# Kernel tuning notes

Hardware: AMD Instinct MI355X
Metric: run time of the kernel (lower is better)

Reference implementation:

```python
import math
import jax
import jax.numpy as jnp
from jax import lax
import numpy as np

D_MODEL = 1024
BATCH = 32
SEQ = 2048
DEPTH = 2

CHUNK = 64
Q_BLOCK = 128
ROPE_THETA = 10000.0
NORM_EPS = 1e-6

DA_HEADS = 4
DA_QK_DIM = 64
DA_V_DIM = 2 * DA_QK_DIM
DA_WIDTH = DA_HEADS * DA_V_DIM

HG_HEADS = 4
HG_DIM = 128
HG_WIDTH = HG_HEADS * HG_DIM

RW_HEADS = 8
RW_DIM = 64
RW_WIDTH = RW_HEADS * RW_DIM
RW_DECAY_LORA = 64
RW_A_LORA = 64
RW_V_LORA = 32
RW_GATE_LORA = 128
RW_GN_EPS = 64e-5
RW_COLS = (RW_WIDTH, RW_WIDTH, RW_WIDTH, RW_DECAY_LORA, RW_A_LORA, RW_GATE_LORA)
RW_SHIFT_WIDTH = sum(RW_COLS)
RW_SPLIT_IDX = tuple(np.cumsum(RW_COLS)[:-1].tolist())

N_BRANCHES = 3
FFN_HIDDEN = -(-8 * D_MODEL // (3 * 256)) * 256
ADA_WIDTH = 6 * D_MODEL

COL_SIZES = (
    2 * DA_HEADS * DA_QK_DIM, 2 * DA_HEADS * DA_QK_DIM, DA_WIDTH,
    HG_WIDTH, HG_WIDTH, HG_WIDTH, HG_WIDTH,
    RW_SHIFT_WIDTH,
    N_BRANCHES * D_MODEL,
)
IN_COLS = sum(COL_SIZES)
SPLIT_IDX = tuple(np.cumsum(COL_SIZES)[:-1].tolist())


def rms_norm(x, w, eps=NORM_EPS):
    xf = x.astype(jnp.float32)
    y = xf * lax.rsqrt(jnp.mean(xf * xf, axis=-1, keepdims=True) + eps)
    return (y * w.astype(jnp.float32)).astype(x.dtype)


def rope_tables(positions):
    inv_freq = ROPE_THETA ** (-jnp.arange(0, DA_QK_DIM, 2, dtype=jnp.float32) / DA_QK_DIM)
    ang = positions.astype(jnp.float32)[..., None] * inv_freq
    return jnp.cos(ang), jnp.sin(ang)


def apply_rope(x, cos, sin):
    cos = cos[:, :, None, None, :]
    sin = sin[:, :, None, None, :]
    x1, x2 = jnp.split(x, 2, axis=-1)
    return jnp.concatenate([x1 * cos - x2 * sin, x2 * cos + x1 * sin], axis=-1)


def diff_attention(q, k, v, cos, sin, lam_vecs, subln_w, layer_idx):
    Bn, Sn = q.shape[0], q.shape[1]
    q = apply_rope(q.reshape(Bn, Sn, DA_HEADS, 2, DA_QK_DIM).astype(jnp.float32), cos, sin) * (DA_QK_DIM ** -0.5)
    k = apply_rope(k.reshape(Bn, Sn, DA_HEADS, 2, DA_QK_DIM).astype(jnp.float32), cos, sin)
    v = v.reshape(Bn, Sn, DA_HEADS, DA_V_DIM).astype(jnp.float32)
    lam_init = 0.8 - 0.6 * math.exp(-0.3 * layer_idx)
    lv = lam_vecs.astype(jnp.float32)
    lam = jnp.exp(jnp.sum(lv[0] * lv[1])) - jnp.exp(jnp.sum(lv[2] * lv[3])) + lam_init
    outs = []
    for blk in range(Sn // Q_BLOCK):
        start = blk * Q_BLOCK
        end = start + Q_BLOCK
        s = jnp.einsum('bqhme,bkhme->bhmqk', q[:, start:end], k[:, :end])
        q_chunk = (start + jnp.arange(Q_BLOCK)) // CHUNK
        k_chunk = jnp.arange(end) // CHUNK
        allowed = k_chunk[None, :] <= q_chunk[:, None]
        p = jax.nn.softmax(jnp.where(allowed, s, -jnp.inf), axis=-1)
        pd = p[:, :, 0] - lam * p[:, :, 1]
        outs.append(jnp.einsum('bhqk,bkhd->bqhd', pd, v[:, :end]))
    o = jnp.concatenate(outs, axis=1)
    o = rms_norm(o, subln_w) * (1.0 - lam_init)
    return o.reshape(Bn, Sn, DA_WIDTH)


def hgrn2(f_pre, i_in, q_in, g_in, lb, norm_w):
    Bn, Sn = f_pre.shape[0], f_pre.shape[1]
    nc = Sn // CHUNK
    z = f_pre.astype(jnp.float32)
    lb = lb.astype(jnp.float32)
    log_f = jnp.logaddexp(jnp.log(lb), jnp.log1p(-lb) + jax.nn.log_sigmoid(z))
    key = (1.0 - lb) * jax.nn.sigmoid(-z)

    def to_chunks(t):
        return t.astype(jnp.float32).reshape(Bn, nc, CHUNK, HG_HEADS, HG_DIM).transpose(1, 0, 3, 2, 4)

    causal = jnp.tril(jnp.ones((CHUNK, CHUNK), dtype=bool))

    def chunk_step(state, inp):
        qc, kc, vc, lfc = inp
        b = jnp.cumsum(lfc, axis=2)
        rel = jnp.where(causal[:, :, None], b[:, :, :, None, :] - b[:, :, None, :, :], -jnp.inf)
        scores = jnp.einsum('bhqd,bhkd,bhqkd->bhqk', qc, kc, jnp.exp(rel))
        o_intra = jnp.einsum('bhqk,bhkv->bhqv', scores, vc)
        o_inter = jnp.einsum('bhqd,bhdv->bhqv', qc * jnp.exp(b), state)
        b_last = b[:, :, -1:, :]
        new_state = jnp.exp(b_last)[:, :, 0, :, None] * state + jnp.einsum(
            'bhkd,bhkv->bhdv', kc * jnp.exp(b_last - b), vc)
        return new_state, o_intra + o_inter

    s0 = jnp.zeros((Bn, HG_HEADS, HG_DIM, HG_DIM), jnp.float32)
    _, o = lax.scan(chunk_step, s0, (to_chunks(q_in), to_chunks(key), to_chunks(i_in), to_chunks(log_f)))
    o = o.transpose(1, 0, 3, 2, 4).reshape(Bn, Sn, HG_HEADS, HG_DIM)
    g = jax.nn.silu(g_in.astype(jnp.float32)).reshape(Bn, Sn, HG_HEADS, HG_DIM)
    return (rms_norm(o, norm_w) * g).reshape(Bn, Sn, HG_WIDTH)


def rwkv7(u, mu, w0, w2, a0, a2, g2, k_k, k_a, r_k, gn_w, gn_b, v_first, v_res):
    Bn, Sn = u.shape[0], u.shape[1]
    u = u.astype(jnp.float32)
    u_prev = jnp.pad(u, ((0, 0), (1, 0), (0, 0)))[:, :-1]
    u = u + (u_prev - u) * mu
    r, k, v, w_lo, a_lo, g_lo = jnp.split(u, RW_SPLIT_IDX, axis=-1)
    w = -jax.nn.softplus(-(w0 + jnp.tanh(w_lo) @ w2)) - 0.5
    decay = jnp.exp(-jnp.exp(w))
    a = jax.nn.sigmoid(a0 + a_lo @ a2)
    g = jax.nn.sigmoid(g_lo) @ g2
    if v_res is None:
        v_first = v
    else:
        v0, v1, v2 = v_res
        v = v + (v_first - v) * jax.nn.sigmoid(v0 + (v @ v1) @ v2)

    def heads(t):
        return t.reshape(Bn, Sn, RW_HEADS, RW_DIM)

    kk = heads(k * k_k)
    kk = kk * lax.rsqrt(jnp.maximum(jnp.sum(kk * kk, axis=-1, keepdims=True), 1e-24))
    k = k * (1.0 + (a - 1.0) * k_a)
    r_h, k_h, v_h, w_h, a_h = heads(r), heads(k), heads(v), heads(decay), heads(a)

    def step(state, inp):
        r_t, w_t, k_t, v_t, kk_t, a_t = inp
        sa = jnp.einsum('bhvk,bhk->bhv', state, -kk_t)
        state = (state * w_t[:, :, None, :] + sa[..., None] * (kk_t * a_t)[:, :, None, :]
                 + v_t[..., None] * k_t[:, :, None, :])
        return state, jnp.einsum('bhvk,bhk->bhv', state, r_t)

    s0 = jnp.zeros((Bn, RW_HEADS, RW_DIM, RW_DIM), jnp.float32)
    xs = tuple(t.transpose(1, 0, 2, 3) for t in (r_h, w_h, k_h, v_h, kk, a_h))
    _, o = lax.scan(step, s0, xs)
    o = o.transpose(1, 0, 2, 3)
    mean = jnp.mean(o, axis=-1, keepdims=True)
    var = jnp.mean(jnp.square(o - mean), axis=-1, keepdims=True)
    o = (o - mean) * lax.rsqrt(var + RW_GN_EPS) * gn_w.reshape(RW_HEADS, RW_DIM) + gn_b.reshape(RW_HEADS, RW_DIM)
    o = o + jnp.sum(r_h * k_h * r_k, axis=-1, keepdims=True) * v_h
    return o.reshape(Bn, Sn, RW_WIDTH) * g, v_first


def setup_inputs(seed: int = 0) -> dict:
    key = jax.random.key(seed)
    keys = jax.random.split(key, 40)
    counter = [0]

    def nk():
        counter[0] += 1
        return keys[counter[0] - 1]

    def normal(shape, scale):
        return jax.random.normal(nk(), shape, jnp.float32) * scale

    L, D = DEPTH, D_MODEL
    x = normal((BATCH, SEQ, D), 1.0)
    c = normal((BATCH, D), 1.0)
    offset = jax.random.randint(nk(), (BATCH, 1), 0, 1024, dtype=jnp.int32)
    positions = offset + jnp.arange(SEQ, dtype=jnp.int32)[None, :]
    return {
        "x": x,
        "c": c,
        "positions": positions,
        "ada_w": normal((L, D, ADA_WIDTH), 0.5 * D ** -0.5),
        "ada_b": normal((L, ADA_WIDTH), 0.01),
        "norm_mix_w": 1.0 + normal((L, D), 0.05),
        "norm_ffn_w": 1.0 + normal((L, D), 0.05),
        "w_in": normal((L, D, IN_COLS), D ** -0.5),
        "da_lambda": normal((L, 4, DA_QK_DIM), 0.1),
        "da_subln_w": 1.0 + normal((L, DA_V_DIM), 0.05),
        "hg_lb": normal((L, HG_WIDTH), 0.5),
        "hg_norm_w": 1.0 + normal((L, HG_DIM), 0.05),
        "rw_mu": jax.random.uniform(nk(), (L, RW_SHIFT_WIDTH), jnp.float32, 0.0, 1.0),
        "rw_w0": jax.random.uniform(nk(), (L, RW_WIDTH), jnp.float32, -6.0, -1.0),
        "rw_w2": normal((L, RW_DECAY_LORA, RW_WIDTH), RW_DECAY_LORA ** -0.5),
        "rw_a0": normal((L, RW_WIDTH), 0.1),
        "rw_a2": normal((L, RW_A_LORA, RW_WIDTH), RW_A_LORA ** -0.5),
        "rw_g2": normal((L, RW_GATE_LORA, RW_WIDTH), RW_GATE_LORA ** -0.5),
        "rw_k_k": 0.85 + normal((L, RW_WIDTH), 0.05),
        "rw_k_a": 1.0 + normal((L, RW_WIDTH), 0.05),
        "rw_r_k": normal((L, RW_HEADS, RW_DIM), 0.1),
        "rw_gn_w": 1.0 + normal((L, RW_WIDTH), 0.05),
        "rw_gn_b": normal((L, RW_WIDTH), 0.01),
        "rw_v0": normal((L - 1, RW_WIDTH), 0.1),
        "rw_v1": normal((L - 1, RW_WIDTH, RW_V_LORA), RW_WIDTH ** -0.5),
        "rw_v2": normal((L - 1, RW_V_LORA, RW_WIDTH), RW_V_LORA ** -0.5),
        "w_branch_a": normal((L, DA_WIDTH, D), DA_WIDTH ** -0.5),
        "w_branch_b": normal((L, HG_WIDTH, D), HG_WIDTH ** -0.5),
        "w_branch_c": normal((L, RW_WIDTH, D), RW_WIDTH ** -0.5),
        "w_out": normal((L, D, D), D ** -0.5),
        "ffn_w_in": normal((L, D, 2 * FFN_HIDDEN), D ** -0.5),
        "ffn_w_out": normal((L, FFN_HIDDEN, D), FFN_HIDDEN ** -0.5),
        "final_norm_w": 1.0 + normal((D,), 0.05),
    }


def reference(x, c, positions, ada_w, ada_b, norm_mix_w, norm_ffn_w, w_in, da_lambda, da_subln_w,
              hg_lb, hg_norm_w, rw_mu, rw_w0, rw_w2, rw_a0, rw_a2, rw_g2, rw_k_k, rw_k_a, rw_r_k,
              rw_gn_w, rw_gn_b, rw_v0, rw_v1, rw_v2, w_branch_a, w_branch_b, w_branch_c, w_out,
              ffn_w_in, ffn_w_out, final_norm_w):
    dt = x.dtype
    cos, sin = rope_tables(positions)
    lb_all = jnp.cumsum(jax.nn.softmax(hg_lb.astype(jnp.float32), axis=0), axis=0)
    lb_all = lb_all - lb_all[0]
    c_act = jax.nn.silu(c.astype(jnp.float32))
    v_first = None
    for l in range(DEPTH):
        ada = c_act @ ada_w[l].astype(jnp.float32) + ada_b[l].astype(jnp.float32)
        shift1, scale1, gate1, shift2, scale2, gate2 = [t[:, None, :] for t in jnp.split(ada, 6, axis=-1)]

        h = rms_norm(x, norm_mix_w[l]).astype(jnp.float32) * (1.0 + scale1) + shift1
        u = h.astype(dt) @ w_in[l]
        da_q, da_k, da_v, hg_f, hg_i, hg_q, hg_g, rw_u, gates = jnp.split(u, SPLIT_IDX, axis=-1)
        o_a = diff_attention(da_q, da_k, da_v, cos, sin, da_lambda[l], da_subln_w[l], l)
        o_b = hgrn2(hg_f, hg_i, hg_q, hg_g, lb_all[l], hg_norm_w[l])
        v_res = None if l == 0 else (rw_v0[l - 1], rw_v1[l - 1], rw_v2[l - 1])
        o_c, v_first = rwkv7(rw_u, rw_mu[l], rw_w0[l], rw_w2[l], rw_a0[l], rw_a2[l], rw_g2[l],
                             rw_k_k[l], rw_k_a[l], rw_r_k[l], rw_gn_w[l], rw_gn_b[l], v_first, v_res)
        g_a, g_b, g_c = jnp.split(jax.nn.sigmoid(gates.astype(jnp.float32)), N_BRANCHES, axis=-1)
        merged = g_a * (o_a @ w_branch_a[l]) + g_b * (o_b @ w_branch_b[l]) + g_c * (o_c @ w_branch_c[l])
        mix = merged.astype(dt) @ w_out[l]
        x = x + (gate1 * mix).astype(dt)

# ... rest of the reference not shown
```

## Files before the change

### kernel.hip

```cpp
#include <hip/hip_runtime.h>
#include <hip/hip_cooperative_groups.h>
#include <stdint.h>
#include <cstdio>
namespace cg = cooperative_groups;

typedef unsigned short bf16_t;
typedef short bf16x8 __attribute__((ext_vector_type(8)));
typedef float f32x4 __attribute__((ext_vector_type(4)));
typedef float f32x2 __attribute__((ext_vector_type(2)));
#define DEV __device__ __forceinline__
#define PHASE __device__ __forceinline__

#ifndef SINGLE_LAUNCH
#define SINGLE_LAUNCH 1
#endif

constexpr int T_TOK = 65536, DM = 1024, SEQ = 2048, US = 4864, ADAW = 6144, FFH = 2816;
constexpr size_t WIN = 0, WBA = 8650752, WBB = 9175040, WBC = 9699328, WOUT = 10223616, WFI = 11272192,
                 WFO = 17039360, WLAYER = 19922944;
constexpr int SMEM_BYTES = 80896;
constexpr int NPHASE = 20;

struct Params {
  const float* x; const float* c; const int* pos;
// ... 657 lines not shown
        ss = red16_sum(ss);
        if (fr == 0) red[(mt * 16 + fq * 4 + j) * 2 + (wave >> 1)] = ss;
      }
      __syncthreads();
#pragma unroll
      for (int j = 0; j < 4; ++j) {
        const int t = mt * 16 + fq * 4 + j;
        const float rstd = rsqrtf((red[t * 2] + red[t * 2 + 1]) * (1.f / 128.f) + 1e-6f);
        bf16_t* gp = p.u + (tok0 + t) * US + 2560 + h * 128 + nb * 16 + fr;
#pragma unroll
        for (int n = 0; n < 4; ++n) {
          const float g = bf2f(gp[n * 16]);
          gp[n * 16] = f2bf(oo[n][j] * rstd * nw[(nb + n) * 16 + fr] * (g * sigm(g)));
        }
      }
    }
    {
      bf16x8 af[2];
#pragma unroll
      for (int mm = 0; mm < 2; ++mm) af[mm] = *(const bf16x8*)(KT + (wave * 32 + mm * 16 + fr) * 40 + fq * 8);
#pragma unroll
      for (int n = 0; n < 8; ++n) {
        const bf16x8 bb = *(const bf16x8*)(VT + (n * 16 + fr) * 40 + fq * 8);
#pragma unroll
        for (int mm = 0; mm < 2; ++mm) S[mm][n] = MFMA(af[mm], bb, S[mm][n]);
      }
#pragma unroll
      for (int mm = 0; mm < 2; ++mm)
#pragma unroll
        for (int j = 0; j < 4; ++j) {
          const float e = __expf(blast[wave * 32 + mm * 16 + fq * 4 + j]);
#pragma unroll
          for (int n = 0; n < 8; ++n) S[mm][n][j] *= e;
        }
    }
  }
  __syncthreads();
}

DEV uint4 rw_act(const uint4 cur, const uint4 prv, const float* mul8, int mode) {
  const float4 m0 = *(const float4*)(mul8), m1 = *(const float4*)(mul8 + 4);
  const float mm[8] = {m0.x, m0.y, m0.z, m0.w, m1.x, m1.y, m1.z, m1.w};
  float a[8], b[8], o[8];
  UNPACK8(cur, a); UNPACK8(prv, b);
#pragma unroll
  for (int e = 0; e < 8; ++e) {
    float v = a[e] + (b[e] - a[e]) * mm[e];
    if (mode == 1) { const float t = __expf(-2.f * fabsf(v)); const float th = (1.f - t) / (1.f + t); v = (v >= 0.f) ? th : -th; }
    else if (mode == 2) v = sigm(v);
    o[e] = v;
  }
  return PACK8(o);
}
DEV bf16x8 rw_bfrag(const float* W, int k0, int col) {
  float o[8];
#pragma unroll
  for (int e = 0; e < 8; ++e) o[e] = W[(size_t)(k0 + e) * 512 + col];
  return as_frag(PACK8(o));
}

PHASE void rwkv_item(const Params& p, int l, int item, char* smem) {
  const int b = item >> 3, h = item & 7;
  const int tid = opaque_tid(), lane = tid & 63, wave = tid >> 6, fr = lane & 15, fq = lane >> 4;
  float* R = (float*)smem;
  float* K = R + 2048; float* KK = K + 2048; float* W = KK + 2048; float* BB = W + 2048;
  float* V = BB + 2048; float* G = V + 2048; float* O = G + 2048;
  float* cst = O + 2048;
  float* mul = cst + 512;
  bf16_t* rawL = (bf16_t*)smem;
  float* vloL = (float*)(smem + 17424);
  const float* mu = p.rw_mu + (size_t)l * 1792;
  const int hc_n = h * 64 + wave * 16 + fr;
  bf16x8 w2f[2], a2f[2], g2f[4], v2f;
#pragma unroll
  for (int ks = 0; ks < 2; ++ks) {
    w2f[ks] = rw_bfrag(p.rw_w2 + (size_t)l * 64 * 512, ks * 32 + fq * 8, hc_n);
    a2f[ks] = rw_bfrag(p.rw_a2 + (size_t)l * 64 * 512, ks * 32 + fq * 8, hc_n);
  }
#pragma unroll
  for (int ks = 0; ks < 4; ++ks) g2f[ks] = rw_bfrag(p.rw_g2 + (size_t)l * 128 * 512, ks * 32 + fq * 8, hc_n);
  v2f = w2f[0];
  if (l > 0) v2f = rw_bfrag(p.rw_v2, fq * 8, hc_n);
  const float w0c = p.rw_w0[l * 512 + hc_n], a0c = p.rw_a0[l * 512 + hc_n];
  const float v0c = (l > 0) ? p.rw_v0[hc_n] : 0.f;
  const int t_ = tid >> 3, n0 = (tid & 7) * 8;
  __syncthreads();
  if (tid < 64) {
    const int hc = h * 64 + tid;
    cst[tid] = p.rw_k_k[l * 512 + hc]; cst[64 + tid] = p.rw_k_a[l * 512 + hc]; cst[128 + tid] = p.rw_r_k[l * 512 + hc];
    cst[192 + tid] = p.rw_gn_w[l * 512 + hc]; cst[256 + tid] = p.rw_gn_b[l * 512 + hc];
    cst[320 + tid] = mu[hc]; cst[384 + tid] = mu[512 + hc]; cst[448 + tid] = mu[1024 + hc];
  }
  mul[tid] = mu[1536 + tid];
  const float* kkc = cst + n0; const float* kac = cst + 64 + n0; const float* rkc = cst + 128 + n0;
  const float* gnw = cst + 192 + n0; const float* gnb = cst + 256 + n0;
  const float* mur = cst + 320 + n0; const float* muk = cst + 384 + n0; const float* muv = cst + 448 + n0;
  const int kq = lane & 7, row0 = wave * 16 + (lane >> 3), row1 = row0 + 8;
  float S0[8], S1[8];
#pragma unroll
  for (int e = 0; e < 8; ++e) { S0[e] = 0.f; S1[e] = 0.f; }

  uint4 pl0, pl1, pl2, pl3, pl4, pcr, pck, pcv, ppr, ppk, ppv, pvf;
  float4 pvl;
#define RW_PREFETCH(ch_)                                                                                    \
  {                                                                                                         \
    const size_t tk0 = (size_t)b * SEQ + (size_t)(ch_) * 32;                                                 \
    const bf16_t* lb_ = p.u + (tk0 - 1) * US + 3072 + 1536 + (tid & 31) * 8;                                 \
    const int r0_ = tid >> 5;                                                                               \
    pl0 = make_uint4(0, 0, 0, 0); if (!((ch_) == 0 && r0_ == 0)) pl0 = *(const uint4*)(lb_ + (size_t)r0_ * US); \
    pl1 = *(const uint4*)(lb_ + (size_t)(r0_ + 8) * US);                                                     \
    pl2 = *(const uint4*)(lb_ + (size_t)(r0_ + 16) * US);                                                    \
    pl3 = *(const uint4*)(lb_ + (size_t)(r0_ + 24) * US);                                                    \
    pl4 = make_uint4(0, 0, 0, 0); if (tid < 32) pl4 = *(const uint4*)(lb_ + (size_t)32 * US);                \
    const bf16_t* cu_ = p.u + (tk0 + t_) * US + 3072 + h * 64 + n0;                                          \
    pcr = *(const uint4*)cu_; pck = *(const uint4*)(cu_ + 512); pcv = *(const uint4*)(cu_ + 1024);           \
    if ((ch_) == 0 && t_ == 0) { ppr = make_uint4(0, 0, 0, 0); ppk = ppr; ppv = ppr; }                        \
    else { ppr = *(const uint4*)(cu_ - US); ppk = *(const uint4*)(cu_ - US + 512); ppv = *(const uint4*)(cu_ - US + 1024); } \
    if (l > 0) {                                                                                            \
      pvl = *(const float4*)(p.vlo + (tk0 + (tid >> 3)) * 32 + (tid & 7) * 4);                               \
      pvf = *(const uint4*)(p.vfirst + (tk0 + t_) * 512 + h * 64 + n0);                                      \
    } else { pvl = make_float4(0.f, 0.f, 0.f, 0.f); pvf = make_uint4(0, 0, 0, 0); }                          \
  }
  RW_PREFETCH(0)

  for (int ch = 0; ch < 64; ++ch) {
    const size_t tok0 = (size_t)b * SEQ + (size_t)ch * 32;
    __syncthreads();
    {
      const int r0_ = tid >> 5, cc_ = (tid & 31) * 8;
      *(uint4*)(rawL + r0_ * 264 + cc_) = pl0;
      *(uint4*)(rawL + (r0_ + 8) * 264 + cc_) = pl1;
      *(uint4*)(rawL + (r0_ + 16) * 264 + cc_) = pl2;
      *(uint4*)(rawL + (r0_ + 24) * 264 + cc_) = pl3;
      if (tid < 32) *(uint4*)(rawL + 32 * 264 + cc_) = pl4;
      *(float4*)(vloL + (tid >> 3) * 36 + (tid & 7) * 4) = pvl;
    }
    __syncthreads();
    {
      const int cc_ = (tid & 31) * 8, tr = tid >> 5;
      const int mode = (cc_ < 64) ? 1 : ((cc_ < 128) ? 0 : 2);
      uint4 a0, a1, a2, a3;
      a0 = rw_act(*(const uint4*)(rawL + (tr + 1) * 264 + cc_), *(const uint4*)(rawL + tr * 264 + cc_), mul + cc_, mode);
      a1 = rw_act(*(const uint4*)(rawL + (tr + 9) * 264 + cc_), *(const uint4*)(rawL + (tr + 8) * 264 + cc_), mul + cc_, mode);
      a2 = rw_act(*(const uint4*)(rawL + (tr + 17) * 264 + cc_), *(const uint4*)(rawL + (tr + 16) * 264 + cc_), mul + cc_, mode);
      a3 = rw_act(*(const uint4*)(rawL + (tr + 25) * 264 + cc_), *(const uint4*)(rawL + (tr + 24) * 264 + cc_), mul + cc_, mode);
      __syncthreads();
      *(uint4*)(rawL + tr * 264 + cc_) = a0;
      *(uint4*)(rawL + (tr + 8) * 264 + cc_) = a1;
      *(uint4*)(rawL + (tr + 16) * 264 + cc_) = a2;
      *(uint4*)(rawL + (tr + 24) * 264 + cc_) = a3;
    }
    __syncthreads();
#pragma unroll 1
    for (int mt = 0; mt < 2; ++mt) {
      const int row = mt * 16 + fr;
      const bf16_t* ar = rawL + row * 264 + fq * 8;
      f32x4 aw = (f32x4){0.f, 0.f, 0.f, 0.f}, aa = aw, ag = aw, av = aw;
#pragma unroll
      for (int ks = 0; ks < 2; ++ks) {
        aw = MFMA(*(const bf16x8*)(ar + ks * 32), w2f[ks], aw);
        aa = MFMA(*(const bf16x8*)(ar + 64 + ks * 32), a2f[ks], aa);
      }
#pragma unroll
      for (int ks = 0; ks < 4; ++ks) ag = MFMA(*(const bf16x8*)(ar + 128 + ks * 32), g2f[ks], ag);
      if (l > 0) {
        const float4 x0 = *(const float4*)(vloL + row * 36 + fq * 8), x1 = *(const float4*)(vloL + row * 36 + fq * 8 + 4);
        const uint4 pk = make_uint4(pack2(x0.x, x0.y), pack2(x0.z, x0.w), pack2(x1.x, x1.y), pack2(x1.z, x1.w));
        av = MFMA(as_frag(pk), v2f, av);
      }
#pragma unroll
      for (int j = 0; j < 4; ++j) {
        const int t = mt * 16 + fq * 4 + j, n = wave * 16 + fr;
        const float wv = -(w0c + aw[j]);
        const float sp = fmaxf(wv, 0.f) + __logf(1.f + __expf(-fabsf(wv)));
        const float wl = -sp - 0.5f;
        W[t * 64 + n] = __expf(-__expf(wl));
        BB[t * 64 + n] = sigm(a0c + aa[j]);
        G[t * 64 + n] = ag[j];
        if (l > 0) O[t * 64 + n] = sigm(v0c + av[j]);
      }
    }
    __syncthreads();
    {
      const size_t tok = tok0 + t_;
      float cr[8], ck[8], cv[8], pr[8], pk[8], pv[8];
      UNPACK8(pcr, cr); UNPACK8(pck, ck); UNPACK8(pcv, cv);
      UNPACK8(ppr, pr); UNPACK8(ppk, pk); UNPACK8(ppv, pv);
      float kx[8], kkv[8], vs[8], ss = 0.f;
#pragma unroll
      for (int e = 0; e < 8; ++e) {
        R[t_ * 64 + n0 + e] = cr[e] + (pr[e] - cr[e]) * mur[e];
        kx[e] = ck[e] + (pk[e] - ck[e]) * muk[e];
        vs[e] = cv[e] + (pv[e] - cv[e]) * muv[e];
        kkv[e] = kx[e] * kkc[e]; ss += kkv[e] * kkv[e];
      }
      ss = red8_sum(ss);
      const float rn = rsqrtf(fmaxf(ss, 1e-24f));
#pragma unroll
      for (int e = 0; e < 8; ++e) {
        const float a = BB[t_ * 64 + n0 + e];
        const float kn = kkv[e] * rn;
        K[t_ * 64 + n0 + e] = kx[e] * (1.f + (a - 1.f) * kac[e]);
        KK[t_ * 64 + n0 + e] = kn;
        BB[t_ * 64 + n0 + e] = kn * a;
      }
      if (l == 0) {
        *(uint4*)(p.vfirst + tok * 512 + h * 64 + n0) = PACK8(vs);
      } else {
        float vf[8]; UNPACK8(pvf, vf);
#pragma unroll
        for (int e = 0; e < 8; ++e) vs[e] = vs[e] + (vf[e] - vs[e]) * O[t_ * 64 + n0 + e];
      }
#pragma unroll
      for (int e = 0; e < 8; ++e) V[t_ * 64 + n0 + e] = vs[e];
    }
    __syncthreads();
    if (ch + 1 < 64) RW_PREFETCH(ch + 1)
    asm volatile("" ::: "memory");
#pragma unroll 2
    for (int t = 0; t < 32; ++t) {
      const float* base = R + t * 64 + kq * 8;
      const float4 r0 = *(const float4*)(base), r1 = *(const float4*)(base + 4);
      const float4 k0 = *(const float4*)(base + 2048), k1 = *(const float4*)(base + 2048 + 4);
      const float4 q0 = *(const float4*)(base + 4096), q1 = *(const float4*)(base + 4096 + 4);
      const float4 w0 = *(const float4*)(base + 6144), w1 = *(const float4*)(base + 6144 + 4);
      const float4 b0 = *(const float4*)(base + 8192), b1 = *(const float4*)(base + 8192 + 4);
      const float va = V[t * 64 + row0], vb = V[t * 64 + row1];
      const float rr[8] = {r0.x, r0.y, r0.z, r0.w, r1.x, r1.y, r1.z, r1.w};
      const float ww[8] = {w0.x, w0.y, w0.z, w0.w, w1.x, w1.y, w1.z, w1.w};
      const float kk_[8] = {k0.x, k0.y, k0.z, k0.w, k1.x, k1.y, k1.z, k1.w};
      const float qq[8] = {q0.x, q0.y, q0.z, q0.w, q1.x, q1.y, q1.z, q1.w};
      const float bb[8] = {b0.x, b0.y, b0.z, b0.w, b1.x, b1.y, b1.z, b1.w};
      float sa0 = 0.f, sa1 = 0.f;
#pragma unroll
      for (int e = 0; e < 8; ++e) { sa0 += S0[e] * qq[e]; sa1 += S1[e] * qq[e]; }
      sa0 = -red8_sum(sa0); sa1 = -red8_sum(sa1);
      float o0 = 0.f, o1 = 0.f;
#pragma unroll
      for (int e = 0; e < 8; ++e) {
        S0[e] = S0[e] * ww[e] + sa0 * bb[e] + va * kk_[e];
        S1[e] = S1[e] * ww[e] + sa1 * bb[e] + vb * kk_[e];
        o0 += S0[e] * rr[e]; o1 += S1[e] * rr[e];
      }
      o0 = red8_sum(o0); o1 = red8_sum(o1);
      if (kq == 0) { O[t * 64 + row0] = o0; O[t * 64 + row1] = o1; }
    }
    asm volatile("s_waitcnt vmcnt(0)" ::: "memory");
    __syncthreads();
    {
      const size_t tok = tok0 + t_;
      float ov[8], s1 = 0.f, bon = 0.f;
#pragma unroll
      for (int e = 0; e < 8; ++e) {
        ov[e] = O[t_ * 64 + n0 + e]; s1 += ov[e];
        bon += R[t_ * 64 + n0 + e] * K[t_ * 64 + n0 + e] * rkc[e];
      }
      s1 = red8_sum(s1); bon = red8_sum(bon);
      const float mean = s1 * (1.f / 64.f);
      float s2 = 0.f;
#pragma unroll
      for (int e = 0; e < 8; ++e) { const float d = ov[e] - mean; s2 += d * d; }
      s2 = red8_sum(s2);
      const float rstd = rsqrtf(s2 * (1.f / 64.f) + 64e-5f);
      float y[8];
#pragma unroll
      for (int e = 0; e < 8; ++e)
        y[e] = ((ov[e] - mean) * rstd * gnw[e] + gnb[e] + bon * V[t_ * 64 + n0 + e]) * G[t_ * 64 + n0 + e];
      *(uint4*)(p.u + tok * US + 3072 + h * 64 + n0) = PACK8(y);
    }
  }
#undef RW_PREFETCH
  __syncthreads();
}

PHASE void phase_mix(const Params& p, int l, char* smem) {
  int* sitem = (int*)(smem + SMEM_BYTES - 16);
  const int tid0 = opaque_tid();
  while (true) {
    __syncthreads();
    if (tid0 == 0) *sitem = (int)atomicAdd(p.counters + l * 4 + 0, 1u);
    __syncthreads();
    const int item = *sitem;
    if (item >= 256) break;
    rwkv_item(p, l, item, smem);
  }
  while (true) {
    __syncthreads();
    if (tid0 == 0) *sitem = (int)atomicAdd(p.counters + l * 4 + 1, 1u);
    __syncthreads();
    const int item = *sitem;
    if (item >= 128) break;
    hgrn_item(p, l, item, smem);
  }
  while (true) {
    __syncthreads();
    if (tid0 == 0) *sitem = (int)atomicAdd(p.counters + l * 4 + 2, 1u);
    __syncthreads();
    const int item = *sitem;
    if (item >= 4096) break;
    att_item(p, l, item, smem);
  }
}

PHASE void phase_merge(const Params& p, int l, char* smem) {
  const bf16_t* Wl = p.wt + (size_t)l * WLAYER;
  float* Cs = (float*)smem;
  const int tid = opaque_tid();
  for (int it = 0;; ++it) {
    int tm, tn;
    if (!tile_for(it, 512, 16, tm, tn)) break;
    const size_t row0 = (size_t)tm * 128;
    f32x4 acc[4][2], G[4][2], M[4][2];
#pragma unroll
    for (int m = 0; m < 4; ++m)
#pragma unroll
      for (int n = 0; n < 2; ++n) M[m][n] = (f32x4){0.f, 0.f, 0.f, 0.f};
#pragma unroll 1
    for (int br = 0; br < 3; ++br) {
      gemm_tile<2>(tid, p.h + row0 * DM, DM, Wl + WIN + (size_t)(5376 + br * 1024 + tn * 64) * DM, DM, DM, smem, acc);
#pragma unroll
      for (int m = 0; m < 4; ++m)
#pragma unroll
        for (int n = 0; n < 2; ++n)
#pragma unroll
          for (int j = 0; j < 4; ++j) G[m][n][j] = sigm(acc[m][n][j]);
      const int aoff = (br == 0) ? 0 : (br == 1 ? 2560 : 3072);
      const size_t woff = (br == 0) ? WBA : (br == 1 ? WBB : WBC);
      gemm_tile<2>(tid, p.u + row0 * US + aoff, US, Wl + woff + (size_t)(tn * 64) * 512, 512, 512, smem, acc);
#pragma unroll
      for (int m = 0; m < 4; ++m)
#pragma unroll
        for (int n = 0; n < 2; ++n)
#pragma unroll
          for (int j = 0; j < 4; ++j) M[m][n][j] += G[m][n][j] * acc[m][n][j];
    }
    stage_acc<2>(tid, Cs, M);
    __syncthreads();
    {
      const int ch = tid & 7;
#pragma unroll 1
      for (int i = 0; i < 4; ++i) {
        const int r = (tid >> 3) + i * 32;
        const float4 a = *(const float4*)(Cs + r * 68 + ch * 8), b = *(const float4*)(Cs + r * 68 + ch * 8 + 4);
        *(uint4*)(p.u + (row0 + r) * US + 1024 + tn * 64 + ch * 8) = make_uint4(pack2(a.x, a.y), pack2(a.z, a.w), pack2(b.x, b.y), pack2(b.z, b.w));
      }
    }
    __syncthreads();
  }
}

PHASE void phase_gemm_res(const bf16_t* A, int lda, const bf16_t* Wt, int K, const float* xin, float* xout,
                        const float* ada_l, int gate_off, char* smem) {
  float* Cs = (float*)smem;
  const int tid = opaque_tid();
  for (int it = 0;; ++it) {
    int tm, tn;
    if (!tile_for(it, 256, 8, tm, tn)) break;
    const size_t row0 = (size_t)tm * 256;
    f32x4 acc[8][4];
    gemm_tile256(tid, A + row0 * lda, lda, Wt + (size_t)(tn * 128) * K, K, K, smem, acc);
    const float* gate = ada_l + (size_t)(row0 / SEQ) * ADAW + gate_off + tn * 128;
    const int c4 = (tid & 31) * 4;
    const float4 gv = *(const float4*)(gate + c4);
#pragma unroll
    for (int ps = 0; ps < 2; ++ps) {
      if (ps == 0) stage_half<0>(tid, Cs, acc); else stage_half<1>(tid, Cs, acc);
      __syncthreads();
#pragma unroll 1
      for (int i = 0; i < 16; ++i) {
        const int r = (tid >> 5) + i * 8;
        const float4 cv = *(const float4*)(Cs + r * 132 + c4);
        const size_t off = (row0 + RMAP(r, ps)) * DM + tn * 128 + c4;
        const float4 xv = *(const float4*)(xin + off);
        *(float4*)(xout + off) = make_float4(xv.x + gv.x * cv.x, xv.y + gv.y * cv.y, xv.z + gv.z * cv.z, xv.w + gv.w * cv.w);
      }
      __syncthreads();
    }
  }
}

PHASE void phase_ffn_in(const Params& p, int l, char* smem) {
  const bf16_t* Wt = p.wt + (size_t)l * WLAYER + WFI;
  float* Cs = (float*)smem;
  const int tid = opaque_tid();
  for (int it = 0;; ++it) {
    int tm, tn;
    if (!tile_for(it, 256, 44, tm, tn)) break;
    const size_t row0 = (size_t)tm * 256;
    f32x4 acc[8][4];
    gemm_tile256(tid, p.h + row0 * DM, DM, Wt + (size_t)(tn * 128) * DM, DM, DM, smem, acc);
    const int ch = tid & 7;
#pragma unroll
    for (int ps = 0; ps < 2; ++ps) {
      if (ps == 0) stage_half<0>(tid, Cs, acc); else stage_half<1>(tid, Cs, acc);
      __syncthreads();
#pragma unroll 1
      for (int i = 0; i < 4; ++i) {
        const int r = (tid >> 3) + i * 32;
        const float* cp = Cs + r * 132 + ch * 8;
        float o[8];
#pragma unroll
        for (int e = 0; e < 8; ++e) { const float g = cp[e], uu = cp[64 + e]; o[e] = g * sigm(g) * uu; }
        *(uint4*)(p.u + (row0 + RMAP(r, ps)) * FFH + tn * 64 + ch * 8) = PACK8(o);
      }
      __syncthreads();
    }
  }
}

#define XB_TMO      128
#define XB_XCNT(j)  (256  + 64 * (j))
#define XB_XSUB(j)  (1280 + 64 * (j))
#define XB_XGEN(j)  (2304 + 64 * (j))
#define XB_TOP      3328
#define XB_TOPGEN   3392
#define XCD_BAR_WORDS 3456
#define XB_SPIN_CAP (1u << 18)
#define LAS __attribute__((address_space(3)))
DEV unsigned xb_ld(unsigned* p) { return __hip_atomic_load(p, __ATOMIC_RELAXED, __HIP_MEMORY_SCOPE_AGENT); }
DEV unsigned xb_add(unsigned* p, unsigned v) { return __hip_atomic_fetch_add(p, v, __ATOMIC_RELAXED, __HIP_MEMORY_SCOPE_AGENT); }
DEV unsigned xb_xcc_id() { return (unsigned)__builtin_amdgcn_s_getreg((3 << 11) | 20) & 0xFu; }
#define XB_SPIN(cond, bar) do { unsigned _sp = 0; while (cond) { __builtin_amdgcn_s_sleep(1); \
    if ((++_sp & 255u) == 0u) { if (xb_ld(&(bar)[XB_TMO])) break; if (_sp > XB_SPIN_CAP) { atomicAdd(&(bar)[XB_TMO], 1u); break; } } } } while (0)
struct XcdBarrier { unsigned* bar; unsigned x; volatile LAS unsigned* st; };
DEV XcdBarrier xcd_barrier_post(unsigned* bar, volatile LAS unsigned* st) {
  XcdBarrier b; b.bar = bar; b.x = xb_xcc_id(); b.st = st;
  if (threadIdx.x == 0) (void)xb_add(&bar[XB_XCNT(b.x)], 1u);
  return b;
}
DEV void xcd_barrier_complete(unsigned* bar, unsigned x, unsigned& nloc, unsigned& nx) {
  const unsigned G = gridDim.x * gridDim.y * gridDim.z;
  unsigned sum, cnt, mine, sp = 0u;
  for (;;) {
    sum = 0u; cnt = 0u; mine = 0u;
#pragma unroll
    for (unsigned j = 0; j < 16; ++j) { const unsigned c = xb_ld(&bar[XB_XCNT(j)]); sum += c; cnt += (c > 0u) ? 1u : 0u; mine = (j == x) ? c : mine; }
    if (sum == G) break;
    __builtin_amdgcn_s_sleep(1);
    if ((++sp & 255u) == 0u) { if (xb_ld(&bar[XB_TMO])) break; if (sp > XB_SPIN_CAP) { atomicAdd(&bar[XB_TMO], 1u); break; } }
  }
  nloc = mine > 0u ? mine : 1u; nx = cnt > 0u ? cnt : 1u;
}
DEV void xcd_barrier(const XcdBarrier& b) {
  asm volatile("s_waitcnt vmcnt(0)" ::: "memory");
  __syncthreads();
  if (threadIdx.x == 0) {
    unsigned* bar = b.bar;
    __builtin_amdgcn_s_waitcnt(0);
    unsigned nloc = b.st[0], nx = b.st[1];
    if (nloc == 0u) { xcd_barrier_complete(bar, b.x, nloc, nx); b.st[0] = nloc; b.st[1] = nx; }
    const unsigned old = xb_add(&bar[XB_XSUB(b.x)], 1u);
    const unsigned gen = old / nloc;
    if (old + 1u == (gen + 1u) * nloc) {
      __builtin_amdgcn_fence(__ATOMIC_RELEASE, "agent");
      asm volatile("s_waitcnt vmcnt(0)" ::: "memory");
      const unsigned og = xb_add(&bar[XB_TOP], 1u);
      const unsigned tg = og / nx;
      if (og + 1u == (tg + 1u) * nx) xb_add(&bar[XB_TOPGEN], 1u);
      else XB_SPIN(xb_ld(&bar[XB_TOPGEN]) == tg, bar);
      __builtin_amdgcn_fence(__ATOMIC_ACQUIRE, "agent");
      xb_add(&bar[XB_XGEN(b.x)], 1u);
      asm volatile("s_waitcnt vmcnt(0)" ::: "memory");
    } else {
      XB_SPIN(xb_ld(&bar[XB_XGEN(b.x)]) == gen, bar);
      __builtin_amdgcn_fence(__ATOMIC_ACQUIRE, "agent");
      asm volatile("s_waitcnt vmcnt(0)" ::: "memory");
    }
  }
  __syncthreads();
}

__global__ void __launch_bounds__(256, 2) mega(Params p_in, int ph_lo, int ph_hi) {
  extern __shared__ __attribute__((aligned(16))) char smem[];
  cg::grid_group grid = cg::this_grid();
  const Params& p = p_in;
  bool first = true;
#define RUN(ph) if ((ph) >= ph_lo && (ph) < ph_hi)
  unsigned epoch = 0;
  __shared__ unsigned xb_words[4];
  if (threadIdx.x < 4) xb_words[threadIdx.x] = 0u;
  __syncthreads();
  XcdBarrier xb;
  xb.bar = p.counters + 256; xb.x = 0u; xb.st = (volatile LAS unsigned*)xb_words;
#define SYNC { if (!first) { ++epoch; if (epoch == 1) { grid.sync(); xb = xcd_barrier_post(p.counters + 256, (volatile LAS unsigned*)xb_words); } else xcd_barrier(xb); } first = false; }
  RUN(0) { SYNC; phase_prep(p, smem); }
#pragma unroll 1
  for (int l = 0; l < 2; ++l) {
    const int base = 1 + 9 * l;
    const float* ada_l = p.ada + (size_t)l * 32 * ADAW;
    const bf16_t* Wl = p.wt + (size_t)l * WLAYER;
    const float* xin = (l == 0) ? p.x : p.out;
    RUN(base + 0) { SYNC; phase_norm(xin, p.norm_mix_w + l * DM, ada_l, 0, 1024, p.h); }
    RUN(base + 1) { SYNC; phase_gemm_in(p, l, smem); }
    RUN(base + 2) { if (l > 0) { SYNC; phase_vlo(p, l, smem); } }
    RUN(base + 3) { SYNC; phase_mix(p, l, smem); }
    RUN(base + 4) { SYNC; phase_merge(p, l, smem); }
    RUN(base + 5) { SYNC; phase_gemm_res(p.u + 1024, US, Wl + WOUT, DM, xin, p.out, ada_l, 2048, smem); }
    RUN(base + 6) { SYNC; phase_norm(p.out, p.norm_ffn_w + l * DM, ada_l, 3072, 4096, p.h); }
    RUN(base + 7) { SYNC; phase_ffn_in(p, l, smem); }
    RUN(base + 8) { SYNC; phase_gemm_res(p.u, FFH, Wl + WFO, FFH, p.out, p.out, ada_l, 5120, smem); }
  }
  RUN(NPHASE - 1) { SYNC; phase_final(p.out, p.final_norm_w); }
}

extern "C" void kernel_launch(void* const* d_in, const int* in_sizes, int n_in, void* d_out, int out_size, void* d_ws,
                              size_t ws_size, hipStream_t stream) {
  Params p{};
  p.x = (const float*)d_in[0]; p.c = (const float*)d_in[1]; p.pos = (const int*)d_in[2];
  p.ada_w = (const float*)d_in[3]; p.ada_b = (const float*)d_in[4]; p.norm_mix_w = (const float*)d_in[5];
  p.norm_ffn_w = (const float*)d_in[6]; p.w_in = (const float*)d_in[7]; p.da_lambda = (const float*)d_in[8];
  p.da_subln_w = (const float*)d_in[9]; p.hg_lb = (const float*)d_in[10]; p.hg_norm_w = (const float*)d_in[11];
  p.rw_mu = (const float*)d_in[12]; p.rw_w0 = (const float*)d_in[13]; p.rw_w2 = (const float*)d_in[14];
  p.rw_a0 = (const float*)d_in[15]; p.rw_a2 = (const float*)d_in[16]; p.rw_g2 = (const float*)d_in[17];
  p.rw_k_k = (const float*)d_in[18]; p.rw_k_a = (const float*)d_in[19]; p.rw_r_k = (const float*)d_in[20];
  p.rw_gn_w = (const float*)d_in[21]; p.rw_gn_b = (const float*)d_in[22]; p.rw_v0 = (const float*)d_in[23];
  p.rw_v1 = (const float*)d_in[24]; p.rw_v2 = (const float*)d_in[25]; p.w_br_a = (const float*)d_in[26];
  p.w_br_b = (const float*)d_in[27]; p.w_br_c = (const float*)d_in[28]; p.w_out = (const float*)d_in[29];
  p.ffn_w_in = (const float*)d_in[30]; p.ffn_w_out = (const float*)d_in[31]; p.final_norm_w = (const float*)d_in[32];
  p.out = (float*)d_out;
  char* ws = (char*)d_ws;
  size_t off = 0;
  auto take = [&](size_t bytes) { char* r = ws + off; off += (bytes + 255) & ~(size_t)255; return r; };
  p.counters = (unsigned*)take(16384);
  p.wt = (bf16_t*)take(2 * WLAYER * 2);
  p.ada = (float*)take((size_t)2 * 32 * ADAW * 4);
  p.h = (bf16_t*)take((size_t)T_TOK * DM * 2);
  p.u = (bf16_t*)take((size_t)T_TOK * US * 2);
  p.vT = (bf16_t*)take((size_t)T_TOK * 512 * 2);
  p.vfirst = (bf16_t*)take((size_t)T_TOK * 512 * 2);
  p.vlo = (float*)take((size_t)T_TOK * 32 * 4);
  if (off > ws_size) { fprintf(stderr, "workspace too small: need %zu have %zu\n", off, ws_size); return; }

  static int grid_blocks = 0;
  if (!grid_blocks) {
    hipFuncSetAttribute((const void*)mega, hipFuncAttributeMaxDynamicSharedMemorySize, SMEM_BYTES);
    int dev = 0, cus = 0, per_cu = 0;
    hipGetDevice(&dev);
    hipDeviceGetAttribute(&cus, hipDeviceAttributeMultiprocessorCount, dev);
    hipOccupancyMaxActiveBlocksPerMultiprocessor(&per_cu, mega, 256, SMEM_BYTES);
    if (per_cu > 2) per_cu = 2;
    if (per_cu < 1) per_cu = 1;
    grid_blocks = cus * per_cu;
  }
#if SINGLE_LAUNCH
  int lo = 0, hi = NPHASE;
  void* args[] = {&p, &lo, &hi};
  hipError_t e = hipLaunchCooperativeKernel((void*)mega, dim3(grid_blocks), dim3(256), args, SMEM_BYTES, stream);
  if (e != hipSuccess) fprintf(stderr, "cooperative launch failed: %s (grid %d)\n", hipGetErrorString(e), grid_blocks);
#else
  for (int ph = 0; ph < NPHASE; ++ph) {
    if (ph == 3) continue;
    hipLaunchKernelGGL(mega, dim3(grid_blocks), dim3(256), SMEM_BYTES, stream, p, ph, ph + 1);
  }
#endif
}
```

Baseline: 11.89 ms.

## Compute all three branch gate GEMMs in one wide pass sharing A-tile loads

The merge phase used to run three separate 128x64 gate GEMMs over K=1024, reloading the same activation tile each time. A new routine computes all three gate column blocks in a single 128x192 GEMM with a triple-buffered global-to-LDS pipeline. The sigmoid gates are packed to bf16 in registers so they can be applied to each branch-projection result. This cuts redundant A loads and per-GEMM pipeline start-up, but adds register pressure (a 4x6 accumulator plus packed gates) and rounds the gates to bf16.

```diff
diff --git a/kernel.hip b/kernel.hip
--- a/kernel.hip
+++ b/kernel.hip
@@ -983,6 +983,74 @@
   }
 }
 
+DEV void gemm_gates(const int tid, const bf16_t* A, const bf16_t* Wg, int tn, char* smem, unsigned (&Gp)[4][6][2]) {
+  bf16_t* As = (bf16_t*)smem;
+  bf16_t* Bs = As + 3 * 4096;
+  const int lane = tid & 63, wave = tid >> 6, wr = wave >> 1, wc = wave & 1;
+  const int fr = lane & 15, fq = lane >> 4;
+  f32x4 acc[4][6];
+#pragma unroll
+  for (int m = 0; m < 4; ++m)
+#pragma unroll
+    for (int n = 0; n < 6; ++n) acc[m][n] = (f32x4){0.f, 0.f, 0.f, 0.f};
+  const int nk = DM >> 5;
+  const int drow = tid >> 2, dphys = tid & 3, dg = (0 - (tid >> 4)) & 3;
+  const int cofs = (dphys ^ dg) * 8;
+  const bf16_t* Ap = A + (size_t)drow * DM + cofs;
+  const bf16_t* Bp0; const bf16_t* Bp1; const bf16_t* Bp2;
+  {
+    int r = drow;
+    int wcb = r / 96, br = (r % 96) >> 5, c = r & 31;
+    c = (r % 96) & 31;
+    Bp0 = Wg + (size_t)(5376 + br * 1024 + tn * 64 + wcb * 32 + c) * DM + cofs;
+    r = drow + 64; wcb = r / 96; br = (r % 96) >> 5; c = (r % 96) & 31;
+    Bp1 = Wg + (size_t)(5376 + br * 1024 + tn * 64 + wcb * 32 + c) * DM + cofs;
+    r = drow + 128; wcb = r / 96; br = (r % 96) >> 5; c = (r % 96) & 31;
+    Bp2 = Wg + (size_t)(5376 + br * 1024 + tn * 64 + wcb * 32 + c) * DM + cofs;
+  }
+  const int rofs = (fq ^ ((0 - (fr >> 2)) & 3)) * 8;
+#define GG_DMA(st, kk)                                                                                       \
+  {                                                                                                          \
+    __builtin_amdgcn_global_load_lds((const unsigned*)(Ap + (kk) * 32), (unsigned*)(As + (st) * 4096 + tid * 8), 16, 0, 0);                     \
+    __builtin_amdgcn_global_load_lds((const unsigned*)(Ap + (size_t)64 * DM + (kk) * 32), (unsigned*)(As + (st) * 4096 + tid * 8 + 2048), 16, 0, 0); \
+    __builtin_amdgcn_global_load_lds((const unsigned*)(Bp0 + (kk) * 32), (unsigned*)(Bs + (st) * 6144 + tid * 8), 16, 0, 0);                    \
+    __builtin_amdgcn_global_load_lds((const unsigned*)(Bp1 + (kk) * 32), (unsigned*)(Bs + (st) * 6144 + tid * 8 + 2048), 16, 0, 0);             \
+    __builtin_amdgcn_global_load_lds((const unsigned*)(Bp2 + (kk) * 32), (unsigned*)(Bs + (st) * 6144 + tid * 8 + 4096), 16, 0, 0);             \
+  }
+  GG_DMA(0, 0)
+  GG_DMA(1, 1)
+  int st = 0;
+  for (int kt = 0; kt < nk; ++kt) {
+    if (kt + 1 < nk) asm volatile("s_waitcnt vmcnt(5)" ::: "memory");
+    else asm volatile("s_waitcnt vmcnt(0)" ::: "memory");
+    __builtin_amdgcn_s_barrier();
+    asm volatile("" ::: "memory");
+    const int s2 = (st >= 1) ? st - 1 : 2;
+    const bf16_t* Ab = As + st * 4096 + (wr * 64 + fr) * 32 + rofs;
+    const bf16_t* Bb = Bs + st * 6144 + (wc * 96 + fr) * 32 + rofs;
+    bf16x8 bfr[6], af[4];
+#pragma unroll
+    for (int n = 0; n < 6; ++n) bfr[n] = *(const bf16x8*)(Bb + n * 512);
+#pragma unroll
+    for (int m = 0; m < 4; ++m) af[m] = *(const bf16x8*)(Ab + m * 512);
+    if (kt + 2 < nk) GG_DMA(s2, kt + 2)
+#pragma unroll
+    for (int m = 0; m < 4; ++m)
+#pragma unroll
+      for (int n = 0; n < 6; ++n) acc[m][n] = MFMA(af[m], bfr[n], acc[m][n]);
+    st = (st == 2) ? 0 : st + 1;
+  }
+#undef GG_DMA
+  __syncthreads();
+#pragma unroll
+  for (int m = 0; m < 4; ++m)
+#pragma unroll
+    for (int n = 0; n < 6; ++n) {
+      Gp[m][n][0] = pack2(sigm(acc[m][n][0]), sigm(acc[m][n][1]));
+      Gp[m][n][1] = pack2(sigm(acc[m][n][2]), sigm(acc[m][n][3]));
+    }
+}
+
 PHASE void phase_merge(const Params& p, int l, char* smem) {
   const bf16_t* Wl = p.wt + (size_t)l * WLAYER;
   float* Cs = (float*)smem;
@@ -991,29 +1059,27 @@
     int tm, tn;
     if (!tile_for(it, 512, 16, tm, tn)) break;
     const size_t row0 = (size_t)tm * 128;
-    f32x4 acc[4][2], G[4][2], M[4][2];
+    unsigned Gp[4][6][2];
+    gemm_gates(tid, p.h + row0 * DM, Wl + WIN, tn, smem, Gp);
+    f32x4 acc[4][2], M[4][2];
 #pragma unroll
     for (int m = 0; m < 4; ++m)
 #pragma unroll
       for (int n = 0; n < 2; ++n) M[m][n] = (f32x4){0.f, 0.f, 0.f, 0.f};
-#pragma unroll 1
+#pragma unroll
     for (int br = 0; br < 3; ++br) {
-      gemm_tile<2>(tid, p.h + row0 * DM, DM, Wl + WIN + (size_t)(5376 + br * 1024 + tn * 64) * DM, DM, DM, smem, acc);
-#pragma unroll
-      for (int m = 0; m < 4; ++m)
-#pragma unroll
-        for (int n = 0; n < 2; ++n)
-#pragma unroll
-          for (int j = 0; j < 4; ++j) G[m][n][j] = sigm(acc[m][n][j]);
       const int aoff = (br == 0) ? 0 : (br == 1 ? 2560 : 3072);
       const size_t woff = (br == 0) ? WBA : (br == 1 ? WBB : WBC);
       gemm_tile<2>(tid, p.u + row0 * US + aoff, US, Wl + woff + (size_t)(tn * 64) * 512, 512, 512, smem, acc);
 #pragma unroll
       for (int m = 0; m < 4; ++m)
 #pragma unroll
-        for (int n = 0; n < 2; ++n)
-#pragma unroll
-          for (int j = 0; j < 4; ++j) M[m][n][j] += G[m][n][j] * acc[m][n][j];
+        for (int n = 0; n < 2; ++n) {
+          M[m][n][0] += lo16(Gp[m][2 * br + n][0]) * acc[m][n][0];
+          M[m][n][1] += hi16(Gp[m][2 * br + n][0]) * acc[m][n][1];
+          M[m][n][2] += lo16(Gp[m][2 * br + n][1]) * acc[m][n][2];
+          M[m][n][3] += hi16(Gp[m][2 * br + n][1]) * acc[m][n][3];
+        }
     }
     stage_acc<2>(tid, Cs, M);
     __syncthreads();
```

New measurement: 11.55 ms. 2.9% less time.
